# Kernel tuning notes

Measured on AMD Instinct MI355X. Metric: run time of the kernel, lower is better.

Reference implementation:

```python
"""Streaming-encoder hybrid trunk: DEPTH layers, each = pre-RMSNorm -> one combined input projection feeding three
parallel chunk-causal token mixers (stick-breaking attention, differential attention with ALiBi, chunked attention
with learned clipped relative-position bias) -> per-branch projection to D_MODEL -> per-channel sigmoid-gated merge
-> one output projection -> residual; then pre-RMSNorm -> SwiGLU FFN -> residual.

Inputs:  x (BATCH, SEQ, D_MODEL) float32 plus per-layer parameters stacked on a leading DEPTH axis.
Output:  (BATCH, SEQ, D_MODEL) float32.
"""
import math
import jax, jax.numpy as jnp
from jax import lax
import numpy as np

D_MODEL = 1024
BATCH = 16
SEQ = 2048
DEPTH = 4

CHUNK = 64
Q_BLOCK = 128
HEAD_DIM = 64
H_SB = 8
H_DIFF = 4
H_CH = 8
N_PAST_CHUNKS = 8
BAND = (N_PAST_CHUNKS + 1) * CHUNK
REL_CLIP = 128
W_SB = H_SB * HEAD_DIM
W_DIFF = H_DIFF * 2 * HEAD_DIM
W_CH = H_CH * HEAD_DIM
N_BRANCH = 3
D_FF = int(math.ceil(8 * D_MODEL / 3 / 256)) * 256
RMS_EPS = 1e-6
_SIZES = (W_SB, W_SB, W_SB, W_DIFF, W_DIFF, W_DIFF, W_CH, W_CH, W_CH, N_BRANCH * D_MODEL)
N_IN = int(sum(_SIZES))
_SPLIT_POINTS = tuple(int(v) for v in np.cumsum(_SIZES)[:-1])


def alibi_slopes(n):
    return np.asarray([2.0 ** (-8.0 * (i + 1) / n) for i in range(n)], dtype=np.float32)


def rms_norm(x, g):
    xf = x.astype(jnp.float32)
    y = xf * lax.rsqrt(jnp.mean(xf * xf, axis=-1, keepdims=True) + RMS_EPS)
    return (y * g.astype(jnp.float32)).astype(x.dtype)


def to_heads(t, n_heads):
    b, s, _ = t.shape
    return t.reshape(b, s, n_heads, -1).transpose(0, 2, 1, 3)


def merge_heads(t):
    b, h, s, d = t.shape
    return t.transpose(0, 2, 1, 3).reshape(b, s, h * d)


def stick_breaking_attention(q, k, v):
    b, h, s, d = q.shape
    nqb = s // Q_BLOCK
    scale = d ** -0.5
    kpos = jnp.arange(s)
    qb = q.reshape(b, h, nqb, Q_BLOCK, d).transpose(2, 0, 1, 3, 4)

    def block(args):
        q_blk, i = args
        qpos = i * Q_BLOCK + jnp.arange(Q_BLOCK)
        z = jnp.einsum('bhqd,bhkd->bhqk', q_blk, k, preferred_element_type=jnp.float32) * scale
        strict = kpos[None, :] < qpos[:, None]
        log_beta = jax.nn.log_sigmoid(z)
        log_1m = jnp.where(strict, jax.nn.log_sigmoid(-z), 0.0)
        after = lax.cumsum(log_1m, axis=3, reverse=True) - log_1m
        w = jnp.where(strict, jnp.exp(log_beta + after), 0.0)
        return jnp.einsum('bhqk,bhkd->bhqd', w.astype(v.dtype), v)

    out = lax.map(block, (qb, jnp.arange(nqb)))
    return out.transpose(1, 2, 0, 3, 4).reshape(b, h, s, d)


def diff_attention(q, k, v, lam, slopes):
    b, h, _, s, d = q.shape
    nqb = s // Q_BLOCK
    scale = d ** -0.5
    kpos = jnp.arange(s)
    qb = q.reshape(b, h, 2, nqb, Q_BLOCK, d).transpose(3, 0, 1, 2, 4, 5)

    def block(args):
        q_blk, i = args
        qpos = i * Q_BLOCK + jnp.arange(Q_BLOCK)
        allowed = (kpos[None, :] // CHUNK) <= (qpos[:, None] // CHUNK)
        dist = jnp.abs(qpos[:, None] - kpos[None, :]).astype(jnp.float32)
        bias = -slopes[:, None, None] * dist[None]
        logits = jnp.einsum('bhmqd,bhmkd->bhmqk', q_blk, k, preferred_element_type=jnp.float32) * scale
        logits = jnp.where(allowed[None, None, None], logits + bias[None, :, None], -jnp.inf)
        p = jax.nn.softmax(logits, axis=-1)
        w = p[:, :, 0] - lam * p[:, :, 1]
        return jnp.einsum('bhqk,bhkd->bhqd', w.astype(v.dtype), v)

    out = lax.map(block, (qb, jnp.arange(nqb)))
    return out.transpose(1, 2, 0, 3, 4).reshape(b, h, s, 2 * d)


def chunked_rel_attention(q, k, v, rel_bias):
    b, h, s, d = q.shape
    nc = s // CHUNK
    pad = N_PAST_CHUNKS * CHUNK
    scale = d ** -0.5
    kp = jnp.pad(k, ((0, 0), (0, 0), (pad, 0), (0, 0)))
    vp = jnp.pad(v, ((0, 0), (0, 0), (pad, 0), (0, 0)))
    qc = q.reshape(b, h, nc, CHUNK, d).transpose(2, 0, 1, 3, 4)
    koff = jnp.arange(BAND)
    rel = (pad + jnp.arange(CHUNK))[:, None] - koff[None, :]
    bias = rel_bias[:, jnp.clip(rel, -REL_CLIP, REL_CLIP) + REL_CLIP].astype(jnp.float32)

    def one_chunk(args):
        q_c, c = args
        start = c * CHUNK
        k_band = lax.dynamic_slice_in_dim(kp, start, BAND, axis=2)
        v_band = lax.dynamic_slice_in_dim(vp, start, BAND, axis=2)
        valid = (start + koff) >= pad
        logits = jnp.einsum('bhqd,bhkd->bhqk', q_c, k_band, preferred_element_type=jnp.float32) * scale
        logits = jnp.where(valid[None, None, None, :], logits + bias[None], -jnp.inf)
        p = jax.nn.softmax(logits, axis=-1)
        return jnp.einsum('bhqk,bhkd->bhqd', p.astype(v_band.dtype), v_band)

    out = lax.map(one_chunk, (qc, jnp.arange(nc)))
    return out.transpose(1, 2, 0, 3, 4).reshape(b, h, s, d)


def setup_inputs(seed: int = 0) -> dict:
    key = jax.random.key(seed)
    ks = jax.random.split(key, 17)
    n = jax.random.normal
    f32 = jnp.float32
    return {
        "x": n(ks[0], (BATCH, SEQ, D_MODEL), f32),
        "norm_mix_g": 1.0 + 0.02 * n(ks[1], (DEPTH, D_MODEL), f32),
        "w_in": n(ks[2], (DEPTH, D_MODEL, N_IN), f32) * D_MODEL ** -0.5,
        "b_gate": 0.1 * n(ks[3], (DEPTH, N_BRANCH, D_MODEL), f32),
        "qk_g_diff": 1.0 + 0.02 * n(ks[4], (DEPTH, 2, HEAD_DIM), f32),
        "lambda_qk": 0.1 * n(ks[5], (DEPTH, 4, HEAD_DIM), f32),
        "subln_g": 1.0 + 0.02 * n(ks[6], (DEPTH, 2 * HEAD_DIM), f32),
        "qk_g_ch": 1.0 + 0.02 * n(ks[7], (DEPTH, 2, HEAD_DIM), f32),
        "rel_bias": 0.1 * n(ks[8], (DEPTH, H_CH, 2 * REL_CLIP + 1), f32),
        "w_branch_sb": n(ks[9], (DEPTH, W_SB, D_MODEL), f32) * W_SB ** -0.5,
        "w_branch_diff": n(ks[10], (DEPTH, W_DIFF, D_MODEL), f32) * W_DIFF ** -0.5,
        "w_branch_ch": n(ks[11], (DEPTH, W_CH, D_MODEL), f32) * W_CH ** -0.5,
        "w_out": n(ks[12], (DEPTH, D_MODEL, D_MODEL), f32) * D_MODEL ** -0.5,
        "norm_ffn_g": 1.0 + 0.02 * n(ks[13], (DEPTH, D_MODEL), f32),
        "w_gu": n(ks[14], (DEPTH, D_MODEL, 2 * D_FF), f32) * D_MODEL ** -0.5,
        "w_down": n(ks[15], (DEPTH, D_FF, D_MODEL), f32) * D_FF ** -0.5,
    }


def reference(x, norm_mix_g, w_in, b_gate, qk_g_diff, lambda_qk, subln_g, qk_g_ch, rel_bias,
              w_branch_sb, w_branch_diff, w_branch_ch, w_out, norm_ffn_g, w_gu, w_down):
    b, s, _ = x.shape
    slopes = jnp.asarray(alibi_slopes(H_DIFF))
    for l in range(DEPTH):
        h = rms_norm(x, norm_mix_g[l])
        proj = h @ w_in[l]
        (q_a, k_a, v_a, q_b, k_b, v_b, q_c, k_c, v_c, g_lin) = jnp.split(proj, _SPLIT_POINTS, axis=-1)

        o_a = merge_heads(stick_breaking_attention(to_heads(q_a, H_SB), to_heads(k_a, H_SB), to_heads(v_a, H_SB)))

        qb = rms_norm(q_b.reshape(b, s, H_DIFF, 2, HEAD_DIM).transpose(0, 2, 3, 1, 4), qk_g_diff[l, 0])
        kb = rms_norm(k_b.reshape(b, s, H_DIFF, 2, HEAD_DIM).transpose(0, 2, 3, 1, 4), qk_g_diff[l, 1])
        vb = to_heads(v_b, H_DIFF)
        lam_init = 0.8 - 0.6 * math.exp(-0.3 * l)
        lq = lambda_qk[l].astype(jnp.float32)
        lam = jnp.exp(jnp.sum(lq[0] * lq[1])) - jnp.exp(jnp.sum(lq[2] * lq[3])) + lam_init
        ob = diff_attention(qb, kb, vb, lam, slopes)
        o_b = merge_heads(rms_norm(ob, subln_g[l]) * (1.0 - lam_init))

        qc = rms_norm(to_heads(q_c, H_CH), qk_g_ch[l, 0])
        kc = rms_norm(to_heads(k_c, H_CH), qk_g_ch[l, 1])
        o_c = merge_heads(chunked_rel_attention(qc, kc, to_heads(v_c, H_CH), rel_bias[l]))

        gates = jax.nn.sigmoid(g_lin.reshape(b, s, N_BRANCH, D_MODEL) + b_gate[l])
        merged = (gates[:, :, 0] * (o_a @ w_branch_sb[l])
                  + gates[:, :, 1] * (o_b @ w_branch_diff[l])
                  + gates[:, :, 2] * (o_c @ w_branch_ch[l]))
        x = x + merged @ w_out[l]

        h2 = rms_norm(x, norm_ffn_g[l])
        gate, up = jnp.split(h2 @ w_gu[l], 2, axis=-1)
        x = x + (jax.nn.silu(gate) * up) @ w_down[l]
    return x
```

## Files before the change

kernel.hip:

```cpp
#include <hip/hip_runtime.h>
#include <hip/hip_cooperative_groups.h>
#include <cstdio>
#include <cstdint>
namespace cg = cooperative_groups;
#define GAS __attribute__((address_space(1)))
namespace pg8 {
#define PG8_LAS __attribute__((address_space(3)))
typedef unsigned short bf16_t;
typedef short bf16x8 __attribute__((ext_vector_type(8)));
typedef float f32x4 __attribute__((ext_vector_type(4)));
typedef unsigned u32x4 __attribute__((ext_vector_type(4)));
constexpr int BM = 256, BK = 64, HALF = 128, HTB = HALF * BK * 2  , STAGE_BYTES = 8 * HTB, NXCD = 8, WGM = 4;

__host__ __device__ __forceinline__ int lds_byte(int r, int c) { const int st = (r >> 4) * 2 + (c >> 5), rr = r & 15, cc = c & 31, ob = rr * 64 + cc * 2; return st * 1024 + (ob ^ (((ob >> 9) & 1) << 5)); }
__host__ __device__ __forceinline__ void stage_rc(int b, int& R, int& C) { const int st = b / 1024, sb = b % 1024, swz = sb ^ (((sb >> 9) & 1) << 5); R = (st >> 1) * 16 + swz / 64; C = (st & 1) * 32 + (swz % 64) / 2; }
__host__ __device__ __forceinline__ int perm32(int rho) { const int n = rho >> 4, i = rho & 15; return 8 * (i >> 2) + 4 * n + (i & 3); }

struct Unit { int pm, pn; };
struct Gemm { const __attribute__((address_space(1))) bf16_t* A; const __attribute__((address_space(1))) bf16_t* Bt; int M, N, K; };

struct StaticOrder {
    int nM, nN, nwg, G, c;
    __host__ __device__ void init(int M, int N, int G_, int c_) { nM = M / BM; nN = N / BM; nwg = nM * nN; G = G_; c = c_; }
    __host__ __device__ bool next(int i, Unit& u) const {
// ... 10 lines not shown
typedef __bf16 bf16x2_t __attribute__((ext_vector_type(2)));
typedef unsigned u32x2 __attribute__((ext_vector_type(2)));
__device__ __forceinline__ unsigned cvt_pk_bf16(float lo, float hi) { f32x2 v = {lo, hi}; bf16x2_t b = __builtin_convertvector(v, bf16x2_t); return __builtin_bit_cast(unsigned, b); }
__device__ __forceinline__ float bf_lo(unsigned u) { return __uint_as_float(u << 16); }
__device__ __forceinline__ float bf_hi(unsigned u) { return __uint_as_float(u & 0xffff0000u); }
constexpr int MROWS = 32768;
constexpr float LOG2E = 1.4426950408889634f;
__device__ __forceinline__ float sigmoid_f(float x) { return __builtin_amdgcn_rcpf(1.0f + __builtin_amdgcn_exp2f(-x * LOG2E)); }
__device__ __forceinline__ float row_rs(const GAS float* rowss, int row) {
    const GAS f32x4* p = (const GAS f32x4*)(rowss + (size_t)row * 16); const f32x4 a = p[0], b = p[1], c = p[2], d = p[3];
    const float s = ((a[0] + a[1]) + (a[2] + a[3])) + ((b[0] + b[1]) + (b[2] + b[3])) + ((c[0] + c[1]) + (c[2] + c[3])) + ((d[0] + d[1]) + (d[2] + d[3]));
    return __builtin_amdgcn_rsqf(s * (1.0f / 1024.0f) + 1e-6f);
}
struct EpiQKV {
    static constexpr bool PERM = true, AFTER_DRAIN = false, CHAIN = false;
    GAS bf16_t* QKV; const GAS float* rowss; GAS float* ss;
    __device__ __forceinline__ void operator()(const f32x4 (&acc)[2][2][4][2], const Unit& u, int wr, int wc, int fr, int fq) const {
        const int row0 = u.pm * BM + wr * 64 + fr; const int t = u.pn >> 1, colt = (u.pn & 1) * 256;
        GAS bf16_t* base = QKV + (size_t)t * MROWS * 512; const int col0 = colt + wc * 32 + 8 * fq;
        const int sidx = (t == 1) ? 0 : (t == 2) ? 1 : (t == 5) ? 2 : (t == 7) ? 3 : -1;
#pragma unroll
        for (int ai = 0; ai < 2; ++ai)
#pragma unroll
            for (int m = 0; m < 4; ++m) { const int row = row0 + ai * HALF + m * 16; const float rs = row_rs(rowss, row); GAS bf16_t* rowp = base + (size_t)row * 512 + col0;
#pragma unroll
                for (int bj = 0; bj < 2; ++bj) { const f32x4 v0 = acc[ai][bj][m][0] * rs, v1 = acc[ai][bj][m][1] * rs;
                    u32x4 w; w.x = cvt_pk_bf16(v0[0], v0[1]); w.y = cvt_pk_bf16(v0[2], v0[3]); w.z = cvt_pk_bf16(v1[0], v1[1]); w.w = cvt_pk_bf16(v1[2], v1[3]);
                    *(GAS u32x4*)(rowp + bj * HALF) = w;
                    if (sidx >= 0) { float q = ((v0[0] * v0[0] + v0[1] * v0[1]) + (v0[2] * v0[2] + v0[3] * v0[3])) + ((v1[0] * v1[0] + v1[1] * v1[1]) + (v1[2] * v1[2] + v1[3] * v1[3]));
                        q += __shfl_xor(q, 16); q += __shfl_xor(q, 32);
                        if (fq == 0) ss[((size_t)sidx * MROWS + row) * 16 + (colt >> 5) + 4 * bj + wc] = q; } } }
    }
};
struct EpiQKVG {
    static constexpr bool PERM = true, AFTER_DRAIN = false, CHAIN = false;
    EpiQKV q; GAS bf16_t* g01; GAS bf16_t* g2; const GAS float* bias;
    __device__ __forceinline__ void operator()(const f32x4 (&acc)[2][2][4][2], const Unit& u, int wr, int wc, int fr, int fq) const {
        if (u.pn < 18) { q(acc, u, wr, wc, fr, fq); return; }
        const int c = u.pn - 18, br = c >> 2; GAS bf16_t* G = (br < 2) ? g01 + (size_t)br * MROWS * 1024 : g2;
        const int row0 = u.pm * BM + wr * 64 + fr; const int col0 = (c & 3) * BM + wc * 32 + 8 * fq;
        f32x4 bv[2][2];
#pragma unroll
        for (int bj = 0; bj < 2; ++bj)
#pragma unroll
            for (int n = 0; n < 2; ++n) bv[bj][n] = *(const GAS f32x4*)(bias + br * 1024 + col0 + bj * HALF + 4 * n);
#pragma unroll
        for (int ai = 0; ai < 2; ++ai)
#pragma unroll
            for (int m = 0; m < 4; ++m) { const int row = row0 + ai * HALF + m * 16; const float rs = row_rs(q.rowss, row); GAS bf16_t* rowp = G + (size_t)row * 1024 + col0;
#pragma unroll
                for (int bj = 0; bj < 2; ++bj) { const f32x4 v0 = acc[ai][bj][m][0] * rs + bv[bj][0], v1 = acc[ai][bj][m][1] * rs + bv[bj][1];
                    u32x4 w; w.x = cvt_pk_bf16(fmaxf(sigmoid_f(v0[0]), 1e-30f), fmaxf(sigmoid_f(v0[1]), 1e-30f)); w.y = cvt_pk_bf16(fmaxf(sigmoid_f(v0[2]), 1e-30f), fmaxf(sigmoid_f(v0[3]), 1e-30f));
                    w.z = cvt_pk_bf16(fmaxf(sigmoid_f(v1[0]), 1e-30f), fmaxf(sigmoid_f(v1[1]), 1e-30f)); w.w = cvt_pk_bf16(fmaxf(sigmoid_f(v1[2]), 1e-30f), fmaxf(sigmoid_f(v1[3]), 1e-30f));
                    *(GAS u32x4*)(rowp + bj * HALF) = w; } }
    }
};
struct EpiBranch {
    static constexpr bool PERM = true, AFTER_DRAIN = false, CHAIN = true;
    const GAS bf16_t* g01; const GAS bf16_t* g2; GAS bf16_t* Mg;
    __device__ __forceinline__ bool keep(const Unit& u) const { return (u.pm >> 7) < 2; }
    __device__ __forceinline__ void operator()(f32x4 (&acc)[2][2][4][2], const Unit& u, int wr, int wc, int fr, int fq) const {
        const int br = u.pm >> 7, pm = u.pm & 127, pn = u.pn & 3;
        const int row0 = pm * BM + wr * 64 + fr; const int col0 = pn * BM + wc * 32 + 8 * fq;
#pragma unroll
// ... 9 lines not shown
                        for (int e = 0; e < 4; ++e) { s0[e] *= __builtin_amdgcn_rcpf(fmaxf(d0[e], 1e-30f)); s1[e] *= __builtin_amdgcn_rcpf(fmaxf(d1[e], 1e-30f)); }
                        acc[ai][bj][m][0] *= s0; acc[ai][bj][m][1] *= s1;
                    } else { const f32x4 v0 = acc[ai][bj][m][0] * s0, v1 = acc[ai][bj][m][1] * s1;
                        u32x4 w; w.x = cvt_pk_bf16(v0[0], v0[1]); w.y = cvt_pk_bf16(v0[2], v0[3]); w.z = cvt_pk_bf16(v1[0], v1[1]); w.w = cvt_pk_bf16(v1[2], v1[3]);
                        *(GAS u32x4*)(mp + bj * HALF) = w; } } }
    }
};
struct GateOrder {
    int G, c;
    __device__ bool next(int i, Unit& u) const { const int j = i / 3, br = i - 3 * j; const int pmn = c + j * G; if (pmn >= 512) return false; u.pm = pmn >> 2; u.pn = br * 4 + (pmn & 3); return true; }
    __device__ __forceinline__ void a_ready(const Unit&) const {}
    __device__ __forceinline__ void done(const Unit&) const {}
};
struct BranchOrder {
    int G, c;
    __device__ bool next(int i, Unit& u) const { const int j = i / 3, br = i - 3 * j; int pmn;
        if ((G & 7) == 0 && 512 % G == 0) { const int per = G >> 3, J = 512 / G; if (j >= J) return false; pmn = (c / per) * (per * J) + (c % per) + per * j; } else { pmn = c + j * G; if (pmn >= 512) return false; }
        u.pm = br * 128 + (pmn >> 2); u.pn = br * 4 + (pmn & 3); return true; }
    __device__ __forceinline__ void a_ready(const Unit&) const {}
    __device__ __forceinline__ void done(const Unit&) const {}
};
struct EpiResid {
    static constexpr bool PERM = true, AFTER_DRAIN = false, CHAIN = false;
    GAS float* out; GAS bf16_t* xb; GAS float* rowss;
    __device__ __forceinline__ void operator()(const f32x4 (&acc)[2][2][4][2], const Unit& u, int wr, int wc, int fr, int fq) const {
        const int row0 = u.pm * BM + wr * 64 + fr; const int col0 = u.pn * BM + wc * 32 + 8 * fq;
#pragma unroll
        for (int ai = 0; ai < 2; ++ai)
#pragma unroll
            for (int m = 0; m < 4; ++m) { const int row = row0 + ai * HALF + m * 16; const size_t off = (size_t)row * 1024 + col0; float q = 0.f;
#pragma unroll
                for (int bj = 0; bj < 2; ++bj) { const u32x4 xo = *(const GAS u32x4*)(xb + off + bj * HALF);
                    f32x4 v0 = acc[ai][bj][m][0], v1 = acc[ai][bj][m][1];
                    v0[0] += bf_lo(xo.x); v0[1] += bf_hi(xo.x); v0[2] += bf_lo(xo.y); v0[3] += bf_hi(xo.y); v1[0] += bf_lo(xo.z); v1[1] += bf_hi(xo.z); v1[2] += bf_lo(xo.w); v1[3] += bf_hi(xo.w);
                    if (out) { *(GAS f32x4*)(out + off + bj * HALF) = v0; *(GAS f32x4*)(out + off + bj * HALF + 4) = v1; }
                    u32x4 w; w.x = cvt_pk_bf16(v0[0], v0[1]); w.y = cvt_pk_bf16(v0[2], v0[3]); w.z = cvt_pk_bf16(v1[0], v1[1]); w.w = cvt_pk_bf16(v1[2], v1[3]);
                    if (!out) *(GAS u32x4*)(xb + off + bj * HALF) = w;
                    q += ((v0[0] * v0[0] + v0[1] * v0[1]) + (v0[2] * v0[2] + v0[3] * v0[3])) + ((v1[0] * v1[0] + v1[1] * v1[1]) + (v1[2] * v1[2] + v1[3] * v1[3])); }
                q += __shfl_xor(q, 16); q += __shfl_xor(q, 32);
                if (fq == 0 && !out) rowss[(size_t)row * 16 + u.pn * 4 + wc] = q; }
    }
};
struct EpiSwiGLU {
    static constexpr bool PERM = true, AFTER_DRAIN = false, CHAIN = false;
    GAS bf16_t* H; const GAS float* rowss;
    __device__ __forceinline__ void operator()(const f32x4 (&acc)[2][2][4][2], const Unit& u, int wr, int wc, int fr, int fq) const {
        const int row0 = u.pm * BM + wr * 64 + fr; const int col0 = (u.pn * BM + wc * 32 + 8 * fq) >> 1;
#pragma unroll
        for (int ai = 0; ai < 2; ++ai)
#pragma unroll
            for (int m = 0; m < 4; ++m) { const int row = row0 + ai * HALF + m * 16; const float rs = row_rs(rowss, row); GAS bf16_t* rowp = H + (size_t)row * 2816 + col0;
#pragma unroll
                for (int bj = 0; bj < 2; ++bj) { const f32x4 g = acc[ai][bj][m][0] * rs, uu = acc[ai][bj][m][1] * rs;
                    u32x2 w; w.x = cvt_pk_bf16(g[0] * sigmoid_f(g[0]) * uu[0], g[1] * sigmoid_f(g[1]) * uu[1]); w.y = cvt_pk_bf16(g[2] * sigmoid_f(g[2]) * uu[2], g[3] * sigmoid_f(g[3]) * uu[3]);
                    *(GAS u32x2*)(rowp + bj * (HALF / 2)) = w; } }
// ... 126 lines not shown
namespace att {
#define LAS __attribute__((address_space(3)))
typedef unsigned short bf16_t;
typedef short bf16x8 __attribute__((ext_vector_type(8)));
typedef short s16x4 __attribute__((ext_vector_type(4)));
typedef short v4i16_t __attribute__((ext_vector_type(4)));
typedef float f32x16 __attribute__((ext_vector_type(16)));
typedef float f32x4 __attribute__((ext_vector_type(4)));
typedef unsigned u32x4 __attribute__((ext_vector_type(4)));
typedef unsigned u32x2 __attribute__((ext_vector_type(2)));
constexpr int SEQ = 2048, PITCH = 512, MROWS = 32768;
constexpr size_t BUF = (size_t)MROWS * 512;
constexpr float LOG2E = 1.4426950408889634f, C2 = 0.125f * LOG2E;
constexpr int TAB_OFF = 65536, BC_OFF = 131072 + 512, FL_OFF = BC_OFF + 64, PRM_OFF = 131072 + 4096;
using pg8::cvt_pk_bf16; using pg8::bf_lo; using pg8::bf_hi;
#define WG_BAR() do { asm volatile("s_waitcnt lgkmcnt(0)" ::: "memory"); __builtin_amdgcn_s_barrier(); asm volatile("" ::: "memory"); } while (0)
#define MFMA32(a, b, c) __builtin_amdgcn_mfma_f32_32x32x16_bf16((a), (b), (c), 0, 0, 0)
__device__ __forceinline__ s16x4 vtr(const LAS unsigned char* p) { return __builtin_bit_cast(s16x4, __builtin_amdgcn_ds_read_tr16_b64_v4i16((LAS v4i16_t*)p)); }
__device__ __forceinline__ u32x4 scale8(u32x4 v, float s) { u32x4 o; o.x = cvt_pk_bf16(bf_lo(v.x) * s, bf_hi(v.x) * s); o.y = cvt_pk_bf16(bf_lo(v.y) * s, bf_hi(v.y) * s); o.z = cvt_pk_bf16(bf_lo(v.z) * s, bf_hi(v.z) * s); o.w = cvt_pk_bf16(bf_lo(v.w) * s, bf_hi(v.w) * s); return o; }
__device__ __forceinline__ bf16x8 pack8(const f32x16& p, int s) { u32x4 w; w.x = cvt_pk_bf16(p[8 * s], p[8 * s + 1]); w.y = cvt_pk_bf16(p[8 * s + 2], p[8 * s + 3]); w.z = cvt_pk_bf16(p[8 * s + 4], p[8 * s + 5]); w.w = cvt_pk_bf16(p[8 * s + 6], p[8 * s + 7]); return __builtin_bit_cast(bf16x8, w); }
__device__ __forceinline__ float wave_sum(float v) {
#pragma unroll
    for (int o = 1; o < 64; o <<= 1) v += __shfl_xor(v, o);
    return v; }
struct AttnArgs { GAS bf16_t* qkv; GAS bf16_t* obase; const GAS float* ss; const GAS float* qk_g_diff; const GAS float* lambda_qk; const GAS float* subln_g; const GAS float* qk_g_ch; const GAS float* rel_bias; float lam_init; };

__device__ __forceinline__ void qkt(f32x16& p0, f32x16& p1, const LAS unsigned char* kimg, const bf16x8* qr, int r32, int hi, float cinit = 0.f) {
    const LAS unsigned char* kb = kimg + hi * 1024 + r32 * 16;
#pragma unroll
    for (int r = 0; r < 16; ++r) { p0[r] = cinit; p1[r] = cinit; }
    bf16x8 kf[8];
// ... 75 lines not shown
        for (int j = tid; j < 640; j += 512) { int d = j - 63; d = d < -128 ? -128 : (d > 128 ? 128 : d); T[j] = A.rel_bias[h * 257 + d + 128] * LOG2E; } }
    const GAS bf16_t* ksrc = Kb + (rowbase + lane) * PITCH + h * 64 + wid * 8;
    const GAS bf16_t* vsrc = Vb + (rowbase + 16 * (wid & 3) + (lane >> 2)) * PITCH + h * 64 + (wid >> 2) * 32 + (lane & 3) * 8;
    const GAS float* ksst = ssk + (rowbase + lane) * 16 + 2 * h;
    const int sdst = wid * 1024 + lane * 16;
    u32x4 kreg, vreg;
    float ks0 = 0.f, ks1 = 0.f;
#define LOAD_T(t) do { kreg = *(const GAS u32x4*)(ksrc + (size_t)(t) * 64 * PITCH); vreg = *(const GAS u32x4*)(vsrc + (size_t)(t) * 64 * PITCH); \
        if (VAR == 2) { const GAS float* s_ = ksst + (size_t)(t) * 64 * 16; ks0 = s_[0]; ks1 = s_[1]; } } while (0)
#define WRITE_T(st) do { if (VAR == 2) kreg = scale8(kreg, __builtin_amdgcn_rsqf((ks0 + ks1) * (1.0f / 64.0f) + 1e-6f)); \
        *(LAS u32x4*)(lds + (st) * 16384 + sdst) = kreg; *(LAS u32x4*)(lds + (st) * 16384 + 8192 + sdst) = vreg; } while (0)
#define TILE(i) ((VAR == 0) ? (t_hi - (i)) : (t_lo + (i)))
    const int vl = (4 * hi + ((lane & 15) >> 2)) * 64 + ((lane >> 4) & 1) * 32 + (lane & 3) * 8;
    f32x16 o[2]; o[0] = f32x16{}; o[1] = f32x16{};
    float m_run = -1e30f, l_run = 0.f, pc = 1.0f;
    LOAD_T(TILE(0)); WRITE_T(0); WG_BAR();
    for (int i = 0; i < nT; ++i) {
        const int t = TILE(i); const int st = i & 1;
        if (i + 1 < nT) LOAD_T(TILE(i + 1));
        const bool wdone = (VAR == 0) && (__builtin_amdgcn_ballot_w64(pc != 0.0f) == 0ull);
        const bool active = (VAR == 0) ? (t <= tw && !wdone) : (t <= tw && t >= tw - 8);
        if (active) {
            f32x16 p0, p1;
            if (VAR == 2 && FIX) {
                const LAS float* T = (const LAS float*)(lds + TAB_OFF);
                const bool far = (t <= tw - 3);
                const LAS unsigned char* kimg = lds + st * 16384; const LAS unsigned char* vimg = lds + st * 16384 + 8192;
                const LAS float* Tq = T + (qrow + 63 - 64 * t - 4 * hi);
                float sum0 = 0.f, sum1 = 0.f;
                if (far) {
                    const float ci = T[639] - shift;
// ... 50 lines not shown
                        const float Ro = __shfl_xor(R, 32);
                        G[2 * (4 * p + i4)] = hi ? Ro : R; G[2 * (4 * p + i4) + 1] = hi ? R : Ro; }
                float Ee[8], Eo[8]; Eo[7] = pc;
#pragma unroll
                for (int q = 7; q >= 0; --q) { Ee[q] = Eo[q] * G[2 * q + 1]; if (q > 0) Eo[q - 1] = Ee[q] * G[2 * q]; }
                pc = Ee[0] * G[0];
#pragma unroll
                for (int q = 0; q < 8; ++q) { const float e = hi ? Eo[q] : Ee[q];
#pragma unroll
                    for (int j = 0; j < 4; ++j) { if (q < 4) p0[4 * q + j] *= e; else p1[4 * (q - 4) + j] *= e; } }
            }
            if (!(VAR == 2 && FIX)) pv<2>(o, lds + st * 16384 + 8192, vl, p0, p1);
        }
        if (i + 1 < nT) WRITE_T(st ^ 1);
        if (VAR == 0) { const bool wd2 = (__builtin_amdgcn_ballot_w64(pc != 0.0f) == 0ull); if (lane == 0) ((LAS unsigned*)(lds + FL_OFF))[st * 8 + wid] = wd2 ? 1u : 0u; }
        WG_BAR();
        if (VAR == 0) { const LAS unsigned* fl = (const LAS unsigned*)(lds + FL_OFF) + st * 8; const unsigned all = fl[0] & fl[1] & fl[2] & fl[3] & fl[4] & fl[5] & fl[6] & fl[7];
            if (__builtin_amdgcn_readfirstlane(all)) break; }
    }
    if (VAR == 2) { const float lt = l_run + __shfl_xor(l_run, 32), inv = __builtin_amdgcn_rcpf(lt);
#pragma unroll
        for (int r = 0; r < 16; ++r) { o[0][r] *= inv; o[1][r] *= inv; } }
    store_o<2>(A.obase + (VAR == 0 ? 0 : 2) * BUF + (rowbase + qrow) * PITCH + h * 64, o, hi);
#undef LOAD_T
#undef WRITE_T
#undef TILE
}

__device__ __forceinline__ void unit_a4(const AttnArgs& A, int b, int hg, int c, LAS unsigned char* lds) {
    int tid_ = threadIdx.x; asm volatile("" : "+v"(tid_));
    const int tid = tid_, lane = tid & 63, r32 = lane & 31, hi = lane >> 5; const int wid = __builtin_amdgcn_readfirstlane(tid >> 6);
// ... 5 lines not shown
    const int qd = (wid & 1) * 32 + r32, qrow = 64 * c + qd;
    bf16x8 qr[4];
    { const GAS bf16_t* qp = Qb + (rowbase + qrow) * PITCH + h * 64;
#pragma unroll
      for (int d0 = 0; d0 < 4; ++d0) qr[d0] = __builtin_bit_cast(bf16x8, scale8(*(const GAS u32x4*)(qp + d0 * 16 + hi * 8), C2)); }
    const GAS bf16_t* ksrc = Kb + (rowbase + lane) * PITCH + hg * 256 + wid * 8;
    const GAS bf16_t* vsrc = Vb + (rowbase + 16 * (wid & 3) + (lane >> 2)) * PITCH + hg * 256 + (wid >> 2) * 32 + (lane & 3) * 8;
    const int sdst = wid * 1024 + lane * 16;
    u32x4 kr[4], vr[4];
#define LOAD_T(t) do { const size_t o_ = (size_t)(t) * 64 * PITCH; _Pragma("unroll") for (int j = 0; j < 4; ++j) { kr[j] = *(const GAS u32x4*)(ksrc + o_ + j * 64); vr[j] = *(const GAS u32x4*)(vsrc + o_ + j * 64); } } while (0)
#define WRITE_T(st) do { _Pragma("unroll") for (int j = 0; j < 4; ++j) { *(LAS u32x4*)(lds + (st) * 65536 + j * 8192 + sdst) = kr[j]; *(LAS u32x4*)(lds + (st) * 65536 + 32768 + j * 8192 + sdst) = vr[j]; } } while (0)
    const int vl = (4 * hi + ((lane & 15) >> 2)) * 64 + ((lane >> 4) & 1) * 32 + (lane & 3) * 8;
    f32x16 o[2]; o[0] = f32x16{}; o[1] = f32x16{};
    float pc = 1.0f;
    const int nT = c + 1;
    LOAD_T(c); WRITE_T(0); WG_BAR();
    for (int i = 0; i < nT; ++i) {
        const int t = c - i; const int st = i & 1;
        if (i + 1 < nT) LOAD_T(t - 1);
        const bool wdone = (__builtin_amdgcn_ballot_w64(pc != 0.0f) == 0ull);
        if (!wdone) {
            f32x16 p0, p1; qkt(p0, p1, lds + st * 65536 + hh * 8192, qr, r32, hi);
            const bool diag = (i == 0);
            float G[16];
#pragma unroll
            for (int p = 0; p < 2; ++p)
#pragma unroll
                for (int i4 = 0; i4 < 4; ++i4) { float rr[4];
#pragma unroll
                    for (int j = 0; j < 4; ++j) { const float z = p ? p1[4 * i4 + j] : p0[4 * i4 + j]; float rv = __builtin_amdgcn_rcpf(1.0f + __builtin_amdgcn_exp2f(fminf(z, 80.f)));
                        if (diag) { const int kk = 32 * p + 8 * i4 + 4 * hi + j; if (kk >= qd) rv = 1.0f; }
// ... 3 lines not shown
                    if (p) { p1[4 * i4] = w0; p1[4 * i4 + 1] = w1; p1[4 * i4 + 2] = w2; p1[4 * i4 + 3] = w3; } else { p0[4 * i4] = w0; p0[4 * i4 + 1] = w1; p0[4 * i4 + 2] = w2; p0[4 * i4 + 3] = w3; }
                    const float Ro = __shfl_xor(R, 32);
                    G[2 * (4 * p + i4)] = hi ? Ro : R; G[2 * (4 * p + i4) + 1] = hi ? R : Ro; }
            float Ee[8], Eo[8]; Eo[7] = pc;
#pragma unroll
            for (int q = 7; q >= 0; --q) { Ee[q] = Eo[q] * G[2 * q + 1]; if (q > 0) Eo[q - 1] = Ee[q] * G[2 * q]; }
            pc = Ee[0] * G[0];
#pragma unroll
            for (int q = 0; q < 8; ++q) { const float e = hi ? Eo[q] : Ee[q];
#pragma unroll
                for (int j = 0; j < 4; ++j) { if (q < 4) p0[4 * q + j] *= e; else p1[4 * (q - 4) + j] *= e; } }
            pv<2>(o, lds + st * 65536 + 32768 + hh * 8192, vl, p0, p1);
        }
        if (i + 1 < nT) WRITE_T(st ^ 1);
        { const bool wd2 = (__builtin_amdgcn_ballot_w64(pc != 0.0f) == 0ull); if (lane == 0) ((LAS unsigned*)(lds + FL_OFF))[st * 8 + wid] = wd2 ? 1u : 0u; }
        WG_BAR();
        { const LAS unsigned* fl = (const LAS unsigned*)(lds + FL_OFF) + st * 8; const unsigned all = fl[0] & fl[1] & fl[2] & fl[3] & fl[4] & fl[5] & fl[6] & fl[7];
          if (__builtin_amdgcn_readfirstlane(all)) break; }
    }
    store_o<2>(A.obase + (rowbase + qrow) * PITCH + h * 64, o, hi);
#undef LOAD_T
#undef WRITE_T
}

__device__ __forceinline__ void unit_b(const AttnArgs& A, int b, int h, int qb, LAS unsigned char* lds) {
    int tid_ = threadIdx.x; asm volatile("" : "+v"(tid_));
    const int tid = tid_, lane = tid & 63, r32 = lane & 31, hi = lane >> 5; const int wid = __builtin_amdgcn_readfirstlane(tid >> 6);
    const int mp = wid >> 2, g4 = wid & 3;
    if (wid < 4) __builtin_amdgcn_s_setprio(2); else __builtin_amdgcn_s_setprio(0);
    const size_t rowbase = (size_t)b * SEQ; const int q0 = qb * 128;
    GAS bf16_t* qkv_ = A.qkv; const GAS float* ss_ = A.ss; asm volatile("" : "+s"(qkv_), "+s"(ss_));
// ... 13 lines not shown
    const int nT = 2 * qb + 2; const int tw = 2 * qb + (g4 >> 1);
    const float slope2 = LOG2E * exp2f(-2.0f * (float)(h + 1));
    const GAS bf16_t* ksrc = Kb + (rowbase + lane) * PITCH + h * 128 + wid * 8;
    const GAS bf16_t* vsrc0 = Vb + (rowbase + 16 * (wid & 3) + (lane >> 2)) * PITCH + h * 128 + (wid >> 2) * 32 + (lane & 3) * 8;
    const GAS float* ksst = ssk + (rowbase + lane) * 16 + 4 * h;
    const int sdst = wid * 1024 + lane * 16;
    u32x4 k0r, k1r, v0r, v1r;
    f32x4 kss = {0.f, 0.f, 0.f, 0.f};
#define LOAD_T(t) do { const size_t o_ = (size_t)(t) * 64 * PITCH; k0r = *(const GAS u32x4*)(ksrc + o_); k1r = *(const GAS u32x4*)(ksrc + o_ + 64); v0r = *(const GAS u32x4*)(vsrc0 + o_); v1r = *(const GAS u32x4*)(vsrc0 + o_ + 64); \
        kss = *(const GAS f32x4*)(ksst + (size_t)(t) * 64 * 16); } while (0)
#define WRITE_T(st) do { LAS unsigned char* d_ = lds + (st) * 32768 + sdst; k0r = scale8(k0r, __builtin_amdgcn_rsqf((kss[0] + kss[1]) * (1.0f / 64.0f) + 1e-6f)); k1r = scale8(k1r, __builtin_amdgcn_rsqf((kss[2] + kss[3]) * (1.0f / 64.0f) + 1e-6f)); *(LAS u32x4*)(d_) = k0r; *(LAS u32x4*)(d_ + 8192) = k1r; *(LAS u32x4*)(d_ + 16384) = v0r; *(LAS u32x4*)(d_ + 16384 + 8192) = v1r; } while (0)
    const int vl = (4 * hi + ((lane & 15) >> 2)) * 64 + ((lane >> 4) & 1) * 32 + (lane & 3) * 8;
    f32x16 o[4]; o[0] = f32x16{}; o[1] = f32x16{}; o[2] = f32x16{}; o[3] = f32x16{};
    float l_run = 0.f;
    const int tfirst = [&] { const float dcut = 150.0f / slope2; const float x = ((float)(q0 - 63) - dcut) * (1.0f / 64.0f); int t0 = (x > 0.f) ? (int)x + 1 : 0; return t0 < nT - 1 ? t0 : nT - 1; }();
    LOAD_T(tfirst); WRITE_T(tfirst & 1); WG_BAR();
    for (int t = tfirst; t < nT; ++t) {
        const int st = t & 1;
        if (t + 1 < nT) LOAD_T(t + 1);
        if (t <= tw) {
            f32x16 p0, p1;
            const LAS unsigned char* kimg = lds + st * 32768 + mp * 8192; const LAS unsigned char* vimg = lds + st * 32768 + 16384;
            qkt_half(p0, kimg, qr, r32, hi, -M0, 0); qkt_half(p1, kimg, qr, r32, hi, -M0, 1);
            const float dq = (float)(qrow - 64 * t - 4 * hi);
            float sum0 = 0.f, sum1 = 0.f;
#pragma unroll
            for (int r = 0; r < 16; ++r) { const float kk = (float)((r & 3) + 8 * (r >> 2)); p0[r] = __builtin_amdgcn_exp2f(p0[r] - slope2 * fabsf(dq - kk)); sum0 += p0[r]; }
            pv_half<4>(o, vimg, vl, p0, 0);
#pragma unroll
            for (int r = 0; r < 16; ++r) { const float kk = (float)((r & 3) + 8 * (r >> 2)); p1[r] = __builtin_amdgcn_exp2f(p1[r] - slope2 * fabsf(dq - kk - 32.0f)); sum1 += p1[r]; }
            pv_half<4>(o, vimg, vl, p1, 1);
            l_run += sum0 + sum1;
        }
        if (t + 1 < nT) WRITE_T(st ^ 1);
        WG_BAR();
    }
    const float lt = l_run + __shfl_xor(l_run, 32), inv = __builtin_amdgcn_rcpf(lt);
    LAS float* X = (LAS float*)lds;
    const int xr = g4 * 32 + r32;
    if (mp == 1) { const float f = inv * lam;
#pragma unroll
        for (int bk = 0; bk < 4; ++bk)
#pragma unroll
            for (int r = 0; r < 16; ++r) X[(bk * 32 + (r & 3) + 8 * (r >> 2) + 4 * hi) * 128 + xr] = o[bk][r] * f; }
    WG_BAR();
    if (mp == 0) { float sq = 0.f;
#pragma unroll
        for (int bk = 0; bk < 4; ++bk)
#pragma unroll
            for (int r = 0; r < 16; ++r) { const float v = o[bk][r] * inv - X[(bk * 32 + (r & 3) + 8 * (r >> 2) + 4 * hi) * 128 + xr]; o[bk][r] = v; sq += v * v; }
        sq += __shfl_xor(sq, 32);
        const float rs = __builtin_amdgcn_rsqf(sq * (1.0f / 128.0f) + 1e-6f);
#pragma unroll
        for (int bk = 0; bk < 4; ++bk)
#pragma unroll
            for (int i = 0; i < 4; ++i) { const f32x4 gv = *(const LAS f32x4*)(prm + 160 + bk * 32 + 8 * i + 4 * hi);
#pragma unroll
                for (int j = 0; j < 4; ++j) o[bk][4 * i + j] *= rs * gv[j]; }
        store_o<4>(A.obase + 1 * BUF + (rowbase + qrow) * PITCH + h * 128, o, hi); }
    WG_BAR();
#undef LOAD_T
#undef WRITE_T
}

__device__ __forceinline__ void attn_phase(const AttnArgs& A, GAS unsigned* counters, LAS unsigned char* lds) {
    LAS unsigned* bc = (LAS unsigned*)(lds + BC_OFF);
    if (threadIdx.x < 64) {
        LAS float* prm = (LAS float*)(lds + PRM_OFF); const int ln = threadIdx.x;
        const GAS float* lq = A.lambda_qk; const float s1 = wave_sum(lq[ln] * lq[64 + ln]), s2 = wave_sum(lq[128 + ln] * lq[192 + ln]);
        const float gb = A.qk_g_diff[ln] * A.qk_g_diff[64 + ln], gc = A.qk_g_ch[ln] * A.qk_g_ch[64 + ln]; float gmb = fabsf(gb), gmc = fabsf(gc);
#pragma unroll
        for (int o_ = 1; o_ < 64; o_ <<= 1) { gmb = fmaxf(gmb, __shfl_xor(gmb, o_)); gmc = fmaxf(gmc, __shfl_xor(gmc, o_)); }
        prm[32 + ln] = gb; prm[96 + ln] = gc; prm[160 + ln] = A.subln_g[ln] * (1.0f - A.lam_init); prm[224 + ln] = A.subln_g[64 + ln] * (1.0f - A.lam_init);
        const float M0c = 8.0f * gmc * LOG2E * 1.02f;
        if (ln == 0) { prm[0] = __expf(s1) - __expf(s2) + A.lam_init; prm[1] = 8.0f * gmb * LOG2E * 1.02f; }
        for (int hc = 0; hc < 8; ++hc) { float bmx = -3.0e38f, bmn = 3.0e38f;
            for (int j = ln; j < 257; j += 64) { const float v = A.rel_bias[hc * 257 + j]; bmx = fmaxf(bmx, v); bmn = fminf(bmn, v); }
#pragma unroll
            for (int o_ = 1; o_ < 64; o_ <<= 1) { bmx = fmaxf(bmx, __shfl_xor(bmx, o_)); bmn = fminf(bmn, __shfl_xor(bmn, o_)); }
            if (ln == 0) { prm[2 + hc] = M0c + bmx * LOG2E; prm[10 + hc] = (2.0f * M0c + (bmx - bmn) * LOG2E < 100.0f) ? 1.0f : 0.0f; } }
    }
    WG_BAR();
    const int x0 = (int)(__builtin_amdgcn_s_getreg((3 << 11) | 20) & 7u);
#pragma unroll 1
    for (int qn = 0; qn < 8; ++qn) {
        const int x = (x0 + qn) & 7; GAS unsigned* counter = counters + 64 * x;
        for (;;) {
            if (threadIdx.x == 0) *bc = __hip_atomic_fetch_add(counter, 1u, __ATOMIC_RELAXED, __HIP_MEMORY_SCOPE_AGENT);
            WG_BAR();
            const int idx = (int)__builtin_amdgcn_readfirstlane(*bc);
            WG_BAR();
            if (idx >= 384) break;
            if (idx < 128) { const int jb = idx >> 4; const int bh = 4 * (2 * x + 1 - (jb >> 2)) + (jb & 3); unit_b(A, bh >> 2, bh & 3, 15 - (idx & 15), lds); }
            else if (idx < 256) { const int jc = idx - 128; const int jh = jc >> 3; const int bh = 8 * (2 * x + 1 - (jh >> 3)) + (jh & 7); const int hc = bh & 7;
                const float shift = ((const LAS float*)(lds + PRM_OFF))[2 + hc]; const bool fixc = __builtin_amdgcn_readfirstlane(__float_as_uint(((const LAS float*)(lds + PRM_OFF))[10 + hc])) != 0u;
                if (fixc) unit_ac<2, true>(A, bh >> 3, hc, 7 - (jc & 7), lds, shift);
                else unit_ac<2, false>(A, bh >> 3, hc, 7 - (jc & 7), lds, 0.f); }
            else { const int ja = idx - 256; const int jp = ja >> 5; const int pr = 2 * (2 * x + 1 - (jp >> 1)) + (jp & 1); unit_a4(A, pr >> 1, pr & 1, 31 - (ja & 31), lds); }
        }
    }
    __builtin_amdgcn_s_setprio(0);
}
#undef LAS
#undef MFMA32
#undef WG_BAR
}
#define LAS __attribute__((address_space(3)))
typedef unsigned short bf16_t;
typedef unsigned v4u __attribute__((ext_vector_type(4)));
typedef float f32x4 __attribute__((ext_vector_type(4)));
constexpr int NWAVES = 8;
constexpr int MT = 32768, DM = 1024, NQKV = 4608, NGATE = 3072, NIN = 7680, DFF = 2816, DEPTH = 4;
constexpr size_t MiB = 1u << 20;
constexpr size_t WS_CTL = 0, CTL_BYTES = 65536;
constexpr size_t WS_ROWSS = 1 * MiB, WS_SS = 3 * MiB;
constexpr size_t WS_WIN = 12 * MiB, WS_WB = 27 * MiB, WS_WOUT = 30 * MiB, WS_WGU = 32 * MiB, WS_WDOWN = 43 * MiB;
constexpr size_t WS_XB = 50 * MiB, WS_QKV = 114 * MiB, WS_G2 = 402 * MiB, WS_MERGED = WS_QKV + 3 * 32 * MiB  , WS_ACT = WS_QKV, WS_END = 466 * MiB;
constexpr int LDS_BYTES = 147456;

__device__ __forceinline__ unsigned f2bf(float f) { unsigned u = __builtin_bit_cast(unsigned, f); return (u + 0x7fffu + ((u >> 16) & 1u)) >> 16; }
__device__ __forceinline__ unsigned pk2(float lo, float hi) { return f2bf(lo) | (f2bf(hi) << 16); }
#define LDS_WAIT() asm volatile("s_waitcnt lgkmcnt(0)" ::: "memory")

template <class RowMap> __device__ __forceinline__ void transpose_item(const GAS float* W, int K, int N, GAS bf16_t* WT, const GAS float* gain, LAS float* scr, int item, int lane, RowMap rm) {
    const int nblk = N / 32, kb = item / nblk, nb = item % nblk, k0 = 64 * kb, n0 = 32 * nb;
    const int kr = lane >> 3, nc = 4 * (lane & 7);
    f32x4 v[8]; float gv[8];
#pragma unroll
    for (int i = 0; i < 8; ++i) { v[i] = *(const GAS f32x4*)(W + (size_t)(k0 + kr + 8 * i) * N + n0 + nc); gv[i] = gain ? gain[k0 + kr + 8 * i] : 1.0f; }
#pragma unroll
// ... 140 lines not shown
                if (r < I_B) { transpose_item(w_sb, 512, DM, ((GAS bf16_t*)WSP(WS_WB)), nullptr, scr, r, lane, MapId{0}); continue; } r -= I_B;
                if (r < I_B) { transpose_item(w_df, 512, DM, ((GAS bf16_t*)WSP(WS_WB)), nullptr, scr, r, lane, MapId{1024}); continue; } r -= I_B;
                if (r < I_B) { transpose_item(w_ch, 512, DM, ((GAS bf16_t*)WSP(WS_WB)), nullptr, scr, r, lane, MapId{2048}); continue; } r -= I_B;
                if (r < I_O) { transpose_item(w_out, DM, DM, ((GAS bf16_t*)WSP(WS_WOUT)), nullptr, scr, r, lane, MapId{0}); continue; } r -= I_O;
                if (r < I_GU) { transpose_item(w_gu, DM, 2 * DFF, ((GAS bf16_t*)WSP(WS_WGU)), g_ffn, scr, r, lane, MapGU{}); continue; } r -= I_GU;
                transpose_item(w_down, DFF, DM, ((GAS bf16_t*)WSP(WS_WDOWN)), nullptr, scr, r, lane, MapId{0});
            }
            if (l == 0) {
                for (int m = gw; m < MT; m += NGW) { const GAS f32x4* xr = (const GAS f32x4*)(PTRF(0) + (size_t)m * DM) + lane; f32x4 v[4]; float s = 0.f;
#pragma unroll
                    for (int j = 0; j < 4; ++j) { v[j] = xr[64 * j]; s += (v[j][0] * v[j][0] + v[j][1] * v[j][1]) + (v[j][2] * v[j][2] + v[j][3] * v[j][3]); }
                    s = att::wave_sum(s);
                    GAS unsigned long long* o8 = (GAS unsigned long long*)(((GAS bf16_t*)WSP(WS_XB)) + (size_t)m * DM) + lane;
#pragma unroll
                    for (int j = 0; j < 4; ++j) o8[64 * j] = (unsigned long long)pk2(v[j][0], v[j][1]) | ((unsigned long long)pk2(v[j][2], v[j][3]) << 32);
                    if (lane < 16) ((GAS float*)WSP(WS_ROWSS))[(size_t)m * 16 + lane] = (lane == 0) ? s : 0.f; }
            }
        }
        SEAM(P + 0);
        for (int xs_ = 0; xs_ < EXTRA_SYNC; ++xs_) grid.sync();
        if (IN(P + 1))
_Pragma("unroll 1")
        for (int rep_ = 0; rep_ < REP_G1; ++rep_) {
            int bid = blockIdx.x, Gl = gridDim.x; asm volatile("" : "+s"(bid), "+s"(Gl));
            pg8::Gemm g{((GAS bf16_t*)WSP(WS_XB)), ((GAS bf16_t*)WSP(WS_WIN)), MT, NIN, DM}; pg8::StaticOrder S; S.init(MT, NIN, Gl, bid);
            pg8::EpiQKVG E{pg8::EpiQKV{((GAS bf16_t*)WSP(WS_QKV)), ((GAS float*)WSP(WS_ROWSS)), ((GAS float*)WSP(WS_SS))}, (GAS bf16_t*)OUTP, (GAS bf16_t*)WSP(WS_G2), PTRF(3) + (size_t)l * NGATE};
            pg8::gemm_phase<pg8::EpiQKVG, pg8::StaticOrder, true, true>(lds, g, S, E);
        }
        SEAM(P + 1);
        if (IN(P + 2))
_Pragma("unroll 1")
        for (int rep_ = 0; rep_ < REP_ATT; ++rep_) {
            int bid = blockIdx.x, Gl = gridDim.x; asm volatile("" : "+s"(bid), "+s"(Gl));
            att::AttnArgs A{((GAS bf16_t*)WSP(WS_QKV)), ((GAS bf16_t*)WSP(rep_ + 1 < REP_ATT ? WS_MERGED : WS_QKV)), ((GAS float*)WSP(WS_SS)), PTRF(4) + (size_t)l * 128, PTRF(5) + (size_t)l * 256, PTRF(6) + (size_t)l * 128, PTRF(7) + (size_t)l * 128, PTRF(8) + (size_t)l * 8 * 257, 0.8f - 0.6f * __expf(-0.3f * (float)l)};
            att::attn_phase(A, ((GAS unsigned*)WSP(WS_CTL)) + 8192 + 512 * (l + 4 * rep_), lds);
            if (rep_ + 1 < REP_ATT) grid.sync();
        }
        SEAM(P + 2);
        if (IN(P + 4))
_Pragma("unroll 1")
        for (int rep_ = 0; rep_ < REP_G2; ++rep_) {
// ... 67 lines not shown
```

Measured before the change: 6.892 ms.

## Precompute per-row RMS scales once and simplify scheduling and barriers

Adds a per-row rsqrt buffer, filled during the weight-transpose phase, so the input-projection epilogues read one float per row instead of reducing 16 partial sums on every tile. The branch GEMM tile order drops its XCD-grouped mapping for a plain strided one. The attention unit index mapping is also changed, and the custom lgkmcnt wait plus barrier macro is replaced with __syncthreads. The residual epilogue now always writes the bf16 copy and the row sums even when writing the final fp32 output, which adds some extra stores.

```diff
diff --git a/kernel.hip b/kernel.hip
--- a/kernel.hip
+++ b/kernel.hip
@@ -48,7 +48,7 @@
 }
 struct EpiQKV {
     static constexpr bool PERM = true, AFTER_DRAIN = false, CHAIN = false;
-    GAS bf16_t* QKV; const GAS float* rowss; GAS float* ss;
+    GAS bf16_t* QKV; const GAS float* rowss; GAS float* ss; const GAS float* rs1;
     __device__ __forceinline__ void operator()(const f32x4 (&acc)[2][2][4][2], const Unit& u, int wr, int wc, int fr, int fq) const {
         const int row0 = u.pm * BM + wr * 64 + fr; const int t = u.pn >> 1, colt = (u.pn & 1) * 256;
         GAS bf16_t* base = QKV + (size_t)t * MROWS * 512; const int col0 = colt + wc * 32 + 8 * fq;
@@ -56,7 +56,7 @@
 #pragma unroll
         for (int ai = 0; ai < 2; ++ai)
 #pragma unroll
-            for (int m = 0; m < 4; ++m) { const int row = row0 + ai * HALF + m * 16; const float rs = row_rs(rowss, row); GAS bf16_t* rowp = base + (size_t)row * 512 + col0;
+            for (int m = 0; m < 4; ++m) { const int row = row0 + ai * HALF + m * 16; const float rs = rs1[row]; GAS bf16_t* rowp = base + (size_t)row * 512 + col0;
 #pragma unroll
                 for (int bj = 0; bj < 2; ++bj) { const f32x4 v0 = acc[ai][bj][m][0] * rs, v1 = acc[ai][bj][m][1] * rs;
                     u32x4 w; w.x = cvt_pk_bf16(v0[0], v0[1]); w.y = cvt_pk_bf16(v0[2], v0[3]); w.z = cvt_pk_bf16(v1[0], v1[1]); w.w = cvt_pk_bf16(v1[2], v1[3]);
@@ -81,7 +81,7 @@
 #pragma unroll
         for (int ai = 0; ai < 2; ++ai)
 #pragma unroll
-            for (int m = 0; m < 4; ++m) { const int row = row0 + ai * HALF + m * 16; const float rs = row_rs(q.rowss, row); GAS bf16_t* rowp = G + (size_t)row * 1024 + col0;
+            for (int m = 0; m < 4; ++m) { const int row = row0 + ai * HALF + m * 16; const float rs = q.rs1[row]; GAS bf16_t* rowp = G + (size_t)row * 1024 + col0;
 #pragma unroll
                 for (int bj = 0; bj < 2; ++bj) { const f32x4 v0 = acc[ai][bj][m][0] * rs + bv[bj][0], v1 = acc[ai][bj][m][1] * rs + bv[bj][1];
                     u32x4 w; w.x = cvt_pk_bf16(fmaxf(sigmoid_f(v0[0]), 1e-30f), fmaxf(sigmoid_f(v0[1]), 1e-30f)); w.y = cvt_pk_bf16(fmaxf(sigmoid_f(v0[2]), 1e-30f), fmaxf(sigmoid_f(v0[3]), 1e-30f));
@@ -121,9 +121,7 @@
 };
 struct BranchOrder {
     int G, c;
-    __device__ bool next(int i, Unit& u) const { const int j = i / 3, br = i - 3 * j; int pmn;
-        if ((G & 7) == 0 && 512 % G == 0) { const int per = G >> 3, J = 512 / G; if (j >= J) return false; pmn = (c / per) * (per * J) + (c % per) + per * j; } else { pmn = c + j * G; if (pmn >= 512) return false; }
-        u.pm = br * 128 + (pmn >> 2); u.pn = br * 4 + (pmn & 3); return true; }
+    __device__ bool next(int i, Unit& u) const { const int j = i / 3, br = i - 3 * j; const int pmn = c + j * G; if (pmn >= 512) return false; u.pm = br * 128 + (pmn >> 2); u.pn = br * 4 + (pmn & 3); return true; }
     __device__ __forceinline__ void a_ready(const Unit&) const {}
     __device__ __forceinline__ void done(const Unit&) const {}
 };
@@ -142,10 +140,10 @@
                     v0[0] += bf_lo(xo.x); v0[1] += bf_hi(xo.x); v0[2] += bf_lo(xo.y); v0[3] += bf_hi(xo.y); v1[0] += bf_lo(xo.z); v1[1] += bf_hi(xo.z); v1[2] += bf_lo(xo.w); v1[3] += bf_hi(xo.w);
                     if (out) { *(GAS f32x4*)(out + off + bj * HALF) = v0; *(GAS f32x4*)(out + off + bj * HALF + 4) = v1; }
                     u32x4 w; w.x = cvt_pk_bf16(v0[0], v0[1]); w.y = cvt_pk_bf16(v0[2], v0[3]); w.z = cvt_pk_bf16(v1[0], v1[1]); w.w = cvt_pk_bf16(v1[2], v1[3]);
-                    if (!out) *(GAS u32x4*)(xb + off + bj * HALF) = w;
+                    *(GAS u32x4*)(xb + off + bj * HALF) = w;
                     q += ((v0[0] * v0[0] + v0[1] * v0[1]) + (v0[2] * v0[2] + v0[3] * v0[3])) + ((v1[0] * v1[0] + v1[1] * v1[1]) + (v1[2] * v1[2] + v1[3] * v1[3])); }
                 q += __shfl_xor(q, 16); q += __shfl_xor(q, 32);
-                if (fq == 0 && !out) rowss[(size_t)row * 16 + u.pn * 4 + wc] = q; }
+                if (fq == 0) rowss[(size_t)row * 16 + u.pn * 4 + wc] = q; }
     }
 };
 struct EpiSwiGLU {
@@ -302,7 +300,6 @@
 constexpr float LOG2E = 1.4426950408889634f, C2 = 0.125f * LOG2E;
 constexpr int TAB_OFF = 65536, BC_OFF = 131072 + 512, FL_OFF = BC_OFF + 64, PRM_OFF = 131072 + 4096;
 using pg8::cvt_pk_bf16; using pg8::bf_lo; using pg8::bf_hi;
-#define WG_BAR() do { asm volatile("s_waitcnt lgkmcnt(0)" ::: "memory"); __builtin_amdgcn_s_barrier(); asm volatile("" ::: "memory"); } while (0)
 #define MFMA32(a, b, c) __builtin_amdgcn_mfma_f32_32x32x16_bf16((a), (b), (c), 0, 0, 0)
 __device__ __forceinline__ s16x4 vtr(const LAS unsigned char* p) { return __builtin_bit_cast(s16x4, __builtin_amdgcn_ds_read_tr16_b64_v4i16((LAS v4i16_t*)p)); }
 __device__ __forceinline__ u32x4 scale8(u32x4 v, float s) { u32x4 o; o.x = cvt_pk_bf16(bf_lo(v.x) * s, bf_hi(v.x) * s); o.y = cvt_pk_bf16(bf_lo(v.y) * s, bf_hi(v.y) * s); o.z = cvt_pk_bf16(bf_lo(v.z) * s, bf_hi(v.z) * s); o.w = cvt_pk_bf16(bf_lo(v.w) * s, bf_hi(v.w) * s); return o; }
@@ -408,7 +405,7 @@
     const int vl = (4 * hi + ((lane & 15) >> 2)) * 64 + ((lane >> 4) & 1) * 32 + (lane & 3) * 8;
     f32x16 o[2]; o[0] = f32x16{}; o[1] = f32x16{};
     float m_run = -1e30f, l_run = 0.f, pc = 1.0f;
-    LOAD_T(TILE(0)); WRITE_T(0); WG_BAR();
+    LOAD_T(TILE(0)); WRITE_T(0); __syncthreads();
     for (int i = 0; i < nT; ++i) {
         const int t = TILE(i); const int st = i & 1;
         if (i + 1 < nT) LOAD_T(TILE(i + 1));
@@ -489,7 +486,7 @@
         }
         if (i + 1 < nT) WRITE_T(st ^ 1);
         if (VAR == 0) { const bool wd2 = (__builtin_amdgcn_ballot_w64(pc != 0.0f) == 0ull); if (lane == 0) ((LAS unsigned*)(lds + FL_OFF))[st * 8 + wid] = wd2 ? 1u : 0u; }
-        WG_BAR();
+        __syncthreads();
         if (VAR == 0) { const LAS unsigned* fl = (const LAS unsigned*)(lds + FL_OFF) + st * 8; const unsigned all = fl[0] & fl[1] & fl[2] & fl[3] & fl[4] & fl[5] & fl[6] & fl[7];
             if (__builtin_amdgcn_readfirstlane(all)) break; }
     }
@@ -525,7 +522,7 @@
     f32x16 o[2]; o[0] = f32x16{}; o[1] = f32x16{};
     float pc = 1.0f;
     const int nT = c + 1;
-    LOAD_T(c); WRITE_T(0); WG_BAR();
+    LOAD_T(c); WRITE_T(0); __syncthreads();
     for (int i = 0; i < nT; ++i) {
         const int t = c - i; const int st = i & 1;
         if (i + 1 < nT) LOAD_T(t - 1);
@@ -559,7 +556,7 @@
         }
         if (i + 1 < nT) WRITE_T(st ^ 1);
         { const bool wd2 = (__builtin_amdgcn_ballot_w64(pc != 0.0f) == 0ull); if (lane == 0) ((LAS unsigned*)(lds + FL_OFF))[st * 8 + wid] = wd2 ? 1u : 0u; }
-        WG_BAR();
+        __syncthreads();
         { const LAS unsigned* fl = (const LAS unsigned*)(lds + FL_OFF) + st * 8; const unsigned all = fl[0] & fl[1] & fl[2] & fl[3] & fl[4] & fl[5] & fl[6] & fl[7];
           if (__builtin_amdgcn_readfirstlane(all)) break; }
     }
@@ -603,7 +600,7 @@
     f32x16 o[4]; o[0] = f32x16{}; o[1] = f32x16{}; o[2] = f32x16{}; o[3] = f32x16{};
     float l_run = 0.f;
     const int tfirst = [&] { const float dcut = 150.0f / slope2; const float x = ((float)(q0 - 63) - dcut) * (1.0f / 64.0f); int t0 = (x > 0.f) ? (int)x + 1 : 0; return t0 < nT - 1 ? t0 : nT - 1; }();
-    LOAD_T(tfirst); WRITE_T(tfirst & 1); WG_BAR();
+    LOAD_T(tfirst); WRITE_T(tfirst & 1); __syncthreads();
     for (int t = tfirst; t < nT; ++t) {
         const int st = t & 1;
         if (t + 1 < nT) LOAD_T(t + 1);
@@ -622,7 +619,7 @@
             l_run += sum0 + sum1;
         }
         if (t + 1 < nT) WRITE_T(st ^ 1);
-        WG_BAR();
+        __syncthreads();
     }
     const float lt = l_run + __shfl_xor(l_run, 32), inv = __builtin_amdgcn_rcpf(lt);
     LAS float* X = (LAS float*)lds;
@@ -632,7 +629,7 @@
         for (int bk = 0; bk < 4; ++bk)
 #pragma unroll
             for (int r = 0; r < 16; ++r) X[(bk * 32 + (r & 3) + 8 * (r >> 2) + 4 * hi) * 128 + xr] = o[bk][r] * f; }
-    WG_BAR();
+    __syncthreads();
     if (mp == 0) { float sq = 0.f;
 #pragma unroll
         for (int bk = 0; bk < 4; ++bk)
@@ -647,7 +644,7 @@
 #pragma unroll
                 for (int j = 0; j < 4; ++j) o[bk][4 * i + j] *= rs * gv[j]; }
         store_o<4>(A.obase + 1 * BUF + (rowbase + qrow) * PITCH + h * 128, o, hi); }
-    WG_BAR();
+    __syncthreads();
 #undef LOAD_T
 #undef WRITE_T
 }
@@ -669,30 +666,29 @@
             for (int o_ = 1; o_ < 64; o_ <<= 1) { bmx = fmaxf(bmx, __shfl_xor(bmx, o_)); bmn = fminf(bmn, __shfl_xor(bmn, o_)); }
             if (ln == 0) { prm[2 + hc] = M0c + bmx * LOG2E; prm[10 + hc] = (2.0f * M0c + (bmx - bmn) * LOG2E < 100.0f) ? 1.0f : 0.0f; } }
     }
-    WG_BAR();
+    __syncthreads();
     const int x0 = (int)(__builtin_amdgcn_s_getreg((3 << 11) | 20) & 7u);
 #pragma unroll 1
     for (int qn = 0; qn < 8; ++qn) {
         const int x = (x0 + qn) & 7; GAS unsigned* counter = counters + 64 * x;
         for (;;) {
             if (threadIdx.x == 0) *bc = __hip_atomic_fetch_add(counter, 1u, __ATOMIC_RELAXED, __HIP_MEMORY_SCOPE_AGENT);
-            WG_BAR();
+            __syncthreads();
             const int idx = (int)__builtin_amdgcn_readfirstlane(*bc);
-            WG_BAR();
+            __syncthreads();
             if (idx >= 384) break;
-            if (idx < 128) { const int jb = idx >> 4; const int bh = 4 * (2 * x + 1 - (jb >> 2)) + (jb & 3); unit_b(A, bh >> 2, bh & 3, 15 - (idx & 15), lds); }
-            else if (idx < 256) { const int jc = idx - 128; const int jh = jc >> 3; const int bh = 8 * (2 * x + 1 - (jh >> 3)) + (jh & 7); const int hc = bh & 7;
+            if (idx < 128) { const int bh = x + 8 * (idx >> 4); unit_b(A, bh >> 2, bh & 3, 15 - (idx & 15), lds); }
+            else if (idx < 256) { const int jc = idx - 128; const int bh = x + 8 * (jc >> 3); const int hc = bh & 7;
                 const float shift = ((const LAS float*)(lds + PRM_OFF))[2 + hc]; const bool fixc = __builtin_amdgcn_readfirstlane(__float_as_uint(((const LAS float*)(lds + PRM_OFF))[10 + hc])) != 0u;
                 if (fixc) unit_ac<2, true>(A, bh >> 3, hc, 7 - (jc & 7), lds, shift);
                 else unit_ac<2, false>(A, bh >> 3, hc, 7 - (jc & 7), lds, 0.f); }
-            else { const int ja = idx - 256; const int jp = ja >> 5; const int pr = 2 * (2 * x + 1 - (jp >> 1)) + (jp & 1); unit_a4(A, pr >> 1, pr & 1, 31 - (ja & 31), lds); }
+            else { const int ja = idx - 256; const int pr = x + 8 * (ja >> 5); unit_a4(A, pr >> 1, pr & 1, 31 - (ja & 31), lds); }
         }
     }
     __builtin_amdgcn_s_setprio(0);
 }
 #undef LAS
 #undef MFMA32
-#undef WG_BAR
 }
 #define LAS __attribute__((address_space(3)))
 typedef unsigned short bf16_t;
@@ -702,7 +698,7 @@
 constexpr int MT = 32768, DM = 1024, NQKV = 4608, NGATE = 3072, NIN = 7680, DFF = 2816, DEPTH = 4;
 constexpr size_t MiB = 1u << 20;
 constexpr size_t WS_CTL = 0, CTL_BYTES = 65536;
-constexpr size_t WS_ROWSS = 1 * MiB, WS_SS = 3 * MiB;
+constexpr size_t WS_ROWSS = 1 * MiB, WS_SS = 3 * MiB, WS_RS1 = 11 * MiB;
 constexpr size_t WS_WIN = 12 * MiB, WS_WB = 27 * MiB, WS_WOUT = 30 * MiB, WS_WGU = 32 * MiB, WS_WDOWN = 43 * MiB;
 constexpr size_t WS_XB = 50 * MiB, WS_QKV = 114 * MiB, WS_G2 = 402 * MiB, WS_MERGED = WS_QKV + 3 * 32 * MiB  , WS_ACT = WS_QKV, WS_END = 466 * MiB;
 constexpr int LDS_BYTES = 147456;
@@ -873,7 +869,10 @@
                     GAS unsigned long long* o8 = (GAS unsigned long long*)(((GAS bf16_t*)WSP(WS_XB)) + (size_t)m * DM) + lane;
 #pragma unroll
                     for (int j = 0; j < 4; ++j) o8[64 * j] = (unsigned long long)pk2(v[j][0], v[j][1]) | ((unsigned long long)pk2(v[j][2], v[j][3]) << 32);
-                    if (lane < 16) ((GAS float*)WSP(WS_ROWSS))[(size_t)m * 16 + lane] = (lane == 0) ? s : 0.f; }
+                    if (lane < 16) ((GAS float*)WSP(WS_ROWSS))[(size_t)m * 16 + lane] = (lane == 0) ? s : 0.f;
+                    if (lane == 0) ((GAS float*)WSP(WS_RS1))[m] = __builtin_amdgcn_rsqf(s * (1.0f / 1024.0f) + 1e-6f); }
+            } else {
+                for (int m = gw * 64 + lane; m < MT; m += NGW * 64) ((GAS float*)WSP(WS_RS1))[m] = pg8::row_rs((const GAS float*)WSP(WS_ROWSS), m);
             }
         }
         SEAM(P + 0);
@@ -883,7 +882,7 @@
         for (int rep_ = 0; rep_ < REP_G1; ++rep_) {
             int bid = blockIdx.x, Gl = gridDim.x; asm volatile("" : "+s"(bid), "+s"(Gl));
             pg8::Gemm g{((GAS bf16_t*)WSP(WS_XB)), ((GAS bf16_t*)WSP(WS_WIN)), MT, NIN, DM}; pg8::StaticOrder S; S.init(MT, NIN, Gl, bid);
-            pg8::EpiQKVG E{pg8::EpiQKV{((GAS bf16_t*)WSP(WS_QKV)), ((GAS float*)WSP(WS_ROWSS)), ((GAS float*)WSP(WS_SS))}, (GAS bf16_t*)OUTP, (GAS bf16_t*)WSP(WS_G2), PTRF(3) + (size_t)l * NGATE};
+            pg8::EpiQKVG E{pg8::EpiQKV{((GAS bf16_t*)WSP(WS_QKV)), ((GAS float*)WSP(WS_ROWSS)), ((GAS float*)WSP(WS_SS)), ((const GAS float*)WSP(WS_RS1))}, (GAS bf16_t*)OUTP, (GAS bf16_t*)WSP(WS_G2), PTRF(3) + (size_t)l * NGATE};
             pg8::gemm_phase<pg8::EpiQKVG, pg8::StaticOrder, true, true>(lds, g, S, E);
         }
         SEAM(P + 1);
```

Measured after the change: 6.834 ms. Within noise of the previous version (-0.8%).
